# Optimization experiments

Hardware: AMD Instinct MI355X
Metric: run time of the kernel (lower is better)

Reference implementation:

```python
"""Two layers of a hybrid diffusion / flow-matching backbone over latent tokens.

Each layer: adaLN-modulated RMSNorm -> one combined input projection whose columns feed
(A) a bidirectional RG-LRU branch (centred depthwise conv, forward + backward real-gated
linear recurrences with separate gate/decay parameters, GeLU gate branch) and
(B) a multi-scale PoolFormer branch (four channel groups, centred windows 2/4/8/16,
mean minus token, per-group linear map, per-channel scale), plus two per-channel sigmoid
branch gates. Each branch is projected to D_MODEL, gated, summed, then one output projection.
Then an adaLN-modulated squared-ReLU MLP. Context tokens pass through the same weights,
modulated by c_ctx, and see only context; latent recurrences start from the final context
state of their direction. One final RMSNorm on the latent stream.

Inputs: x (B, SEQ, D), c (B, D), ctx (B, CTX_LEN, D), c_ctx (D,), per-layer parameters
stacked on a leading DEPTH axis. Output: (B, SEQ, D).
"""
import jax, jax.numpy as jnp
from jax import lax

D_MODEL = 1024
BATCH = 4
SEQ = 4096
DEPTH = 2

GRID_W = 64
CTX_LEN = 256
D_LRU = 1024
LRU_HEADS = 16
LRU_HEAD_DIM = D_LRU // LRU_HEADS
CONV_WIDTH = 4
CONV_PAD = (2, 1)
LRU_C = 8.0
D_POOL = 512
POOL_WINDOWS = (2, 4, 8, 16)
POOL_GROUP = D_POOL // len(POOL_WINDOWS)
D_FF = 4 * D_MODEL
N_BRANCH = 2
D_IN = 2 * D_LRU + D_POOL + N_BRANCH * D_MODEL
IN_SPLITS = (D_LRU, 2 * D_LRU, 2 * D_LRU + D_POOL)
N_MOD = 6
EPS = 1e-6


def rms_norm(x, g):
    xf = x.astype(jnp.float32)
    y = xf * lax.rsqrt(jnp.mean(xf * xf, axis=-1, keepdims=True) + EPS)
    return (y * g.astype(jnp.float32)).astype(x.dtype)


def modulate(x, g, shift, scale):
    return rms_norm(x, g) * (1.0 + scale[:, None, :]) + shift[:, None, :]


def depthwise_conv(u, w, b):
    y = lax.conv_general_dilated(
        u, w[:, None, :].astype(u.dtype), window_strides=(1,), padding=[CONV_PAD],
        dimension_numbers=('NWC', 'WIO', 'NWC'), feature_group_count=u.shape[-1])
    return y + b


def rglru_coeffs(uc, w_r, b_r, w_i, b_i, lam):
    bsz, L, _ = uc.shape
    uh = uc.reshape(bsz, L, LRU_HEADS, LRU_HEAD_DIM)
    r = jax.nn.sigmoid(jnp.einsum('blhd,hde->blhe', uh, w_r).reshape(bsz, L, D_LRU) + b_r)
    i = jax.nn.sigmoid(jnp.einsum('blhd,hde->blhe', uh, w_i).reshape(bsz, L, D_LRU) + b_i)
    log_a = -LRU_C * r.astype(jnp.float32) * jax.nn.softplus(-lam.astype(jnp.float32))
    a = jnp.exp(log_a)
    b = jnp.sqrt(-jnp.expm1(2.0 * log_a)) * (i * uc).astype(jnp.float32)
    return a, b


def linear_scan(a, b, h0, reverse):
    if reverse:
        a, b = jnp.flip(a, axis=1), jnp.flip(b, axis=1)
    b = b.at[:, 0].add(a[:, 0] * h0)

    def combine(e1, e2):
        a1, b1 = e1
        a2, b2 = e2
        return a1 * a2, a2 * b1 + b2

    _, h = lax.associative_scan(combine, (a, b), axis=1)
    if reverse:
        h = jnp.flip(h, axis=1)
    return h


def rglru_bidirectional(u_lat, u_ctx, conv_w, conv_b, w_r, b_r, w_i, b_i, lam):
    uc_l = depthwise_conv(u_lat, conv_w, conv_b)
    uc_c = depthwise_conv(u_ctx, conv_w, conv_b)
    h0 = jnp.zeros((u_ctx.shape[0], D_LRU), jnp.float32)
    out_l = jnp.zeros(uc_l.shape, jnp.float32)
    out_c = jnp.zeros(uc_c.shape, jnp.float32)
    for d, rev in enumerate((False, True)):
        a_c, b_c = rglru_coeffs(uc_c, w_r[d], b_r[d], w_i[d], b_i[d], lam[d])
        h_c = linear_scan(a_c, b_c, h0, rev)
        h_final = h_c[:, 0] if rev else h_c[:, -1]
        a_l, b_l = rglru_coeffs(uc_l, w_r[d], b_r[d], w_i[d], b_i[d], lam[d])
        out_l = out_l + linear_scan(a_l, b_l, h_final, rev)
        out_c = out_c + h_c
    return out_l.astype(u_lat.dtype), out_c.astype(u_ctx.dtype)


def pool_mixer(p, pool_w, pool_scale):
    L = p.shape[-2]
    pf = p.astype(jnp.float32)
    cs = jnp.concatenate([jnp.zeros_like(pf[..., :1, :]), jnp.cumsum(pf, axis=-2)], axis=-2)
    t = jnp.arange(L)
    groups = []
    for gi, w in enumerate(POOL_WINDOWS):
        sl = slice(gi * POOL_GROUP, (gi + 1) * POOL_GROUP)
        lo = jnp.clip(t - w // 2, 0, L)
        hi = jnp.clip(t + w - w // 2, 0, L)
        csg = cs[..., sl]
        mean = (jnp.take(csg, hi, axis=-2) - jnp.take(csg, lo, axis=-2)) / (hi - lo).astype(jnp.float32)[:, None]
        groups.append(mean - pf[..., sl])
    m = jnp.stack(groups, axis=-2)
    y = jnp.einsum('bnlgc,gce->bnlge', m.astype(p.dtype), pool_w)
    return y.reshape(p.shape) * pool_scale


def branch_merge(h_lru, g, p_mixed, gt, w_lru_out, w_pool_out, w_o):
    lru_out = (h_lru * jax.nn.gelu(g)) @ w_lru_out
    pool_out = p_mixed @ w_pool_out
    g_lru, g_pool = jnp.split(jax.nn.sigmoid(gt), N_BRANCH, axis=-1)
    return (g_lru * lru_out + g_pool * pool_out) @ w_o


def sq_relu_mlp(h, w1, w2):
    return jnp.square(jax.nn.relu(h @ w1)) @ w2


def setup_inputs(seed: int = 0) -> dict:
    key = jax.random.key(seed)
    ks = jax.random.split(key, 24)
    f32 = jnp.float32
    D, L_ = D_MODEL, DEPTH

    def nrm(k, shape, scale):
        return jax.random.normal(k, shape, f32) * scale

    u = jax.random.uniform(ks[15], (L_, 2, D_LRU), f32, minval=0.9, maxval=0.999)
    return {
        "x": nrm(ks[0], (BATCH, SEQ, D), 1.0),
        "c": nrm(ks[1], (BATCH, D), 1.0),
        "ctx": nrm(ks[2], (BATCH, CTX_LEN, D), 1.0),
        "c_ctx": nrm(ks[3], (D,), 1.0),
        "w_ada": nrm(ks[4], (L_, D, N_MOD * D), 0.5 * D ** -0.5),
        "b_ada": nrm(ks[5], (L_, N_MOD * D), 0.02),
        "norm1_g": 1.0 + nrm(ks[6], (L_, D), 0.05),
        "norm2_g": 1.0 + nrm(ks[7], (L_, D), 0.05),
        "w_in": nrm(ks[8], (L_, D, D_IN), D ** -0.5),
        "conv_w": nrm(ks[9], (L_, CONV_WIDTH, D_LRU), CONV_WIDTH ** -0.5),
        "conv_b": nrm(ks[10], (L_, D_LRU), 0.02),
        "lru_w_r": nrm(ks[11], (L_, 2, LRU_HEADS, LRU_HEAD_DIM, LRU_HEAD_DIM), LRU_HEAD_DIM ** -0.5),
        "lru_b_r": nrm(ks[12], (L_, 2, D_LRU), 0.02),
        "lru_w_i": nrm(ks[13], (L_, 2, LRU_HEADS, LRU_HEAD_DIM, LRU_HEAD_DIM), LRU_HEAD_DIM ** -0.5),
        "lru_b_i": nrm(ks[14], (L_, 2, D_LRU), 0.02),
        "lru_lambda": jnp.log(u) - jnp.log1p(-u),
        "w_lru_out": nrm(ks[16], (L_, D_LRU, D), D_LRU ** -0.5),
        "pool_w": nrm(ks[17], (L_, len(POOL_WINDOWS), POOL_GROUP, POOL_GROUP), POOL_GROUP ** -0.5),
        "pool_scale": 1.0 + nrm(ks[18], (L_, D_POOL), 0.1),
        "w_pool_out": nrm(ks[19], (L_, D_POOL, D), D_POOL ** -0.5),
        "w_o": nrm(ks[20], (L_, D, D), D ** -0.5),
        "mlp_w1": nrm(ks[21], (L_, D, D_FF), D ** -0.5),
        "mlp_w2": nrm(ks[22], (L_, D_FF, D), D_FF ** -0.5),
        "final_g": 1.0 + nrm(ks[23], (D,), 0.05),
    }


def reference(x, c, ctx, c_ctx, w_ada, b_ada, norm1_g, norm2_g, w_in, conv_w, conv_b,
              lru_w_r, lru_b_r, lru_w_i, lru_b_i, lru_lambda, w_lru_out, pool_w, pool_scale,
              w_pool_out, w_o, mlp_w1, mlp_w2, final_g):
    bsz, seq, _ = x.shape
    rows = seq // GRID_W
    silu_c = jax.nn.silu(c)
    silu_cc = jax.nn.silu(c_ctx)[None]
    for l in range(DEPTH):
        last = l == DEPTH - 1
        shift1, scale1, gate1, shift2, scale2, gate2 = jnp.split(silu_c @ w_ada[l] + b_ada[l], N_MOD, axis=-1)
        cshift1, cscale1, cgate1, cshift2, cscale2, cgate2 = jnp.split(silu_cc @ w_ada[l] + b_ada[l], N_MOD, axis=-1)

        h_l = modulate(x, norm1_g[l], shift1, scale1)
        h_c = modulate(ctx, norm1_g[l], cshift1, cscale1)
        u_l, g_l, p_l, gt_l = jnp.split(h_l @ w_in[l], IN_SPLITS, axis=-1)
        if last:
            u_c = h_c @ w_in[l][:, :D_LRU]
        else:
            u_c, g_c, p_c, gt_c = jnp.split(h_c @ w_in[l], IN_SPLITS, axis=-1)
        hl_lru, hc_lru = rglru_bidirectional(u_l, u_c, conv_w[l], conv_b[l], lru_w_r[l], lru_b_r[l],
                                             lru_w_i[l], lru_b_i[l], lru_lambda[l])
        pm_l = pool_mixer(p_l.reshape(bsz, rows, GRID_W, D_POOL), pool_w[l], pool_scale[l]).reshape(bsz, seq, D_POOL)
        y_l = branch_merge(hl_lru, g_l, pm_l, gt_l, w_lru_out[l], w_pool_out[l], w_o[l])
        x = x + gate1[:, None, :] * y_l
        x = x + gate2[:, None, :] * sq_relu_mlp(modulate(x, norm2_g[l], shift2, scale2), mlp_w1[l], mlp_w2[l])

        if not last:
            pm_c = pool_mixer(p_c[:, None], pool_w[l], pool_scale[l])[:, 0]
            y_c = branch_merge(hc_lru, g_c, pm_c, gt_c, w_lru_out[l], w_pool_out[l], w_o[l])
            ctx = ctx + cgate1[:, None, :] * y_c
            ctx = ctx + cgate2[:, None, :] * sq_relu_mlp(modulate(ctx, norm2_g[l], cshift2, cscale2), mlp_w1[l], mlp_w2[l])
    return rms_norm(x, final_g)
```

## Files before the change

kernel.hip:

```cpp
#include <hip/hip_runtime.h>
#include <hip/hip_cooperative_groups.h>
#include <cstdio>
#include <cstdint>
namespace cg = cooperative_groups;
#ifndef MK_PER_PHASE
#define MK_PER_PHASE 0
#endif
__device__ __forceinline__ int opaque_tid() { int t = threadIdx.x; asm volatile("" : "+v"(t) : : "memory"); return t; }
namespace pg8 {
#define PG8_LAS __attribute__((address_space(3)))
typedef unsigned short bf16_t;
typedef short bf16x8 __attribute__((ext_vector_type(8)));
typedef float f32x4 __attribute__((ext_vector_type(4)));
typedef unsigned u32x4 __attribute__((ext_vector_type(4)));
constexpr int BM = 256, BK = 64, HALF = 128, HTB = HALF * BK * 2  , STAGE_BYTES = 8 * HTB, NXCD = 8, WGM = 8;

__host__ __device__ __forceinline__ int lds_byte(int r, int c) { const int st = (r >> 4) * 2 + (c >> 5), rr = r & 15, cc = c & 31, ob = rr * 64 + cc * 2; return st * 1024 + (ob ^ (((ob >> 9) & 1) << 5)); }
__host__ __device__ __forceinline__ void stage_rc(int b, int& R, int& C) { const int st = b / 1024, sb = b % 1024, swz = sb ^ (((sb >> 9) & 1) << 5); R = (st >> 1) * 16 + swz / 64; C = (st & 1) * 32 + (swz % 64) / 2; }
__host__ __device__ __forceinline__ int perm32(int rho) { const int n = rho >> 4, i = rho & 15; return 8 * (i >> 2) + 4 * n + (i & 3); }

struct Unit { int pm, pn, kb, ks; };
struct Gemm { const bf16_t* A; const bf16_t* Bt; int M, N, K, ld; };

struct StaticOrder {
// ... 174 lines not shown
        if (wr == 1) PG8_BAR;
        PG8_WAIT_V(4); PG8_BAR;
        PG8_STAGE(PG8_SB(1, 0), cB + kstep, voffB); PG8_STAGE(PG8_SA(1, 0), cA + kstep, voffA); PG8_STAGE(PG8_SB(1, 1), cB + hstep + kstep, voffB);
        PG8_WAIT_V(6); PG8_BAR;
    }
    for (;;) {
        const bool has_next = S.next(ui + 1, nxt);
        const char* nA = has_next ? (const char*)g.A + (size_t)nxt.pm * tstep + (size_t)nxt.kb * 2 : cA; const char* nB = has_next ? (const char*)g.Bt + (size_t)nxt.pn * tstep + (size_t)nxt.kb * 2 : cB;
        for (int t = 0; t < nt; t += 2) {
            const bool last = (t == nt - 2);
            const char* a1 = cA + (size_t)(t + 1) * kstep;
            const char* a2 = last ? nA : cA + (size_t)(t + 2) * kstep; const char* b2 = last ? nB : cB + (size_t)(t + 2) * kstep;
            const char* a3 = a2 + kstep; const char* b3 = b2 + kstep;
            if (last && has_next) S.a_ready(nxt);
            if constexpr (SP2) {
            PG8_LDB(B0, 0, 0); PG8_LDB(B1, 0, 1); PG8_SCHED; PG8_LDA(At, 0, 0); PG8_STAGE(PG8_SA(1, 1), a1 + hstep, voffA);
            PG8_WAIT_V(8); PG8_WAIT_L(0); PG8_BAR; PG8_MMA(0, 0, At, B0); PG8_MMA(0, 1, At, B1); PG8_BAR; PG8_SCHED;
            PG8_LDA(At, 0, 1); PG8_STAGE(PG8_SB(0, 0), b2, voffB); PG8_STAGE(PG8_SB(0, 1), b2 + hstep, voffB); PG8_STAGE(PG8_SA(0, 0), a2, voffA);
            PG8_WAIT_V(8); PG8_WAIT_L(0); PG8_BAR; PG8_MMA(1, 0, At, B0); PG8_MMA(1, 1, At, B1); PG8_BAR; PG8_SCHED;
            PG8_LDB(B0, 1, 0); PG8_LDB(B1, 1, 1); PG8_SCHED; PG8_LDA(At, 1, 0); PG8_STAGE(PG8_SA(0, 1), a2 + hstep, voffA);
            PG8_WAIT_V(8); PG8_WAIT_L(0); PG8_BAR; PG8_MMA(0, 0, At, B0); PG8_MMA(0, 1, At, B1); PG8_BAR; PG8_SCHED;
            PG8_LDA(At, 1, 1); PG8_STAGE(PG8_SB(1, 0), b3, voffB); PG8_STAGE(PG8_SB(1, 1), b3 + hstep, voffB); PG8_STAGE(PG8_SA(1, 0), a3, voffA);
            PG8_WAIT_V(8); PG8_WAIT_L(0); PG8_BAR; PG8_MMA(1, 0, At, B0); PG8_MMA(1, 1, At, B1); PG8_BAR; PG8_SCHED;
            } else {
            PG8_LDB(B0, 0, 0); PG8_SCHED; PG8_LDA(At, 0, 0); PG8_STAGE(PG8_SA(1, 1), a1 + hstep, voffA);
            PG8_WAIT_L(8); PG8_BAR; PG8_WAIT_L(0); PG8_MMA(0, 0, At, B0); PG8_BAR; PG8_SCHED;
            PG8_LDB(B1, 0, 1); PG8_STAGE(PG8_SB(0, 0), b2, voffB);
            PG8_BAR; PG8_WAIT_L(0); PG8_MMA(0, 1, At, B1); PG8_BAR;
            PG8_LDA(At, 0, 1); PG8_STAGE(PG8_SA(0, 0), a2, voffA);
            PG8_BAR; PG8_WAIT_L(0); PG8_MMA(1, 0, At, B0); PG8_BAR; PG8_SCHED;
            PG8_STAGE(PG8_SB(0, 1), b2 + hstep, voffB);
            PG8_WAIT_V(6); PG8_BAR; PG8_MMA(1, 1, At, B1); PG8_BAR;
            PG8_LDB(B0, 1, 0); PG8_SCHED; PG8_LDA(At, 1, 0); PG8_STAGE(PG8_SA(0, 1), a2 + hstep, voffA);
            PG8_WAIT_L(8); PG8_BAR; PG8_WAIT_L(0); PG8_MMA(0, 0, At, B0); PG8_BAR; PG8_SCHED;
            PG8_LDB(B1, 1, 1); PG8_STAGE(PG8_SB(1, 0), b3, voffB);
            PG8_BAR; PG8_WAIT_L(0); PG8_MMA(0, 1, At, B1); PG8_BAR;
            PG8_LDA(At, 1, 1); PG8_STAGE(PG8_SA(1, 0), a3, voffA);
            PG8_BAR; PG8_WAIT_L(0); PG8_MMA(1, 0, At, B0); PG8_BAR; PG8_SCHED;
            PG8_STAGE(PG8_SB(1, 1), b3 + hstep, voffB);
            PG8_WAIT_V(6); PG8_BAR; PG8_MMA(1, 1, At, B1); PG8_BAR;
            }
        }
        if constexpr (ALIGN_EPI) { if (wr == 0) PG8_BAR; }
        if constexpr (!Epi::AFTER_DRAIN) { E(acc, cur, wr, wc, fr, fq); S.done(cur); }
        if (!has_next) break;
#pragma unroll
        for (int a = 0; a < 2; ++a)
#pragma unroll
            for (int b = 0; b < 2; ++b)
#pragma unroll
                for (int m = 0; m < 4; ++m)
#pragma unroll
                    for (int n = 0; n < 2; ++n) acc[a][b][m][n] = (f32x4){0.f, 0.f, 0.f, 0.f};
        cur = nxt; cA = nA; cB = nB; ++ui;
        if constexpr (ALIGN_EPI) { if (wr == 1) PG8_BAR; }
    }
    PG8_WAIT_V(0);
    if constexpr (!ALIGN_EPI) { if (wr == 0) PG8_BAR; }
    PG8_BAR;
    if constexpr (Epi::AFTER_DRAIN) { E.fused(acc, cur, wr, wc, fr, fq, lds, wid, lane); S.done(cur); }
#undef PG8_SA
#undef PG8_SB
#undef PG8_STAGE
#undef PG8_LDA
#undef PG8_LDB
#undef PG8_MMA
#undef PG8_WAIT_V
#undef PG8_WAIT_L
#undef PG8_BAR
#undef PG8_SCHED
}
}
constexpr int D = 1024, NB = 4, SEQ = 4096, CTX = 256, DEPTH = 2;
constexpr int ML = NB * SEQ, MC = NB * CTX, MT = ML + MC;
constexpr int D_IN = 4608, D_POOL = 512, D_FF = 4096, MODW = 6 * D;
constexpr int TCH = 64;
constexpr int NSUB = TCH / 32, NCL = SEQ / TCH, NCC = CTX / TCH, NLAT = NB * NCL * 16, NCTX = NB * NCC * 16;
constexpr int NQ = NCC + NCL;
constexpr float EPS = 1e-6f;
constexpr size_t MiB = 1u << 20;
constexpr size_t WS_MOD = 0;
constexpr size_t WS_BAR = 256 * 1024;
constexpr size_t WS_SUMM = 244 * MiB;
constexpr size_t WS_CARRY = WS_SUMM + (size_t)NB * 2 * NQ * 2 * 1024 * 4;
constexpr size_t WS_XC = 4 * MiB;
constexpr size_t WS_WIN = 8 * MiB, WS_WLO = 17 * MiB, WS_WPO = 19 * MiB, WS_WO = 20 * MiB, WS_W1 = 22 * MiB, WS_W2 = 30 * MiB;
constexpr size_t WS_GW = 38 * MiB;
constexpr size_t WS_PW = 39 * MiB;
constexpr size_t WS_H = 40 * MiB;
constexpr size_t WS_U = 74 * MiB;
constexpr size_t WS_G = 108 * MiB;
constexpr size_t WS_P = 142 * MiB;
constexpr size_t WS_GT = 159 * MiB;
constexpr size_t WS_PM = 227 * MiB;
constexpr size_t WS_SLAB3 = WS_G;
constexpr size_t WS_SLAB5 = 210 * MiB;
constexpr size_t WS_F = WS_U;
constexpr size_t WS_END = 256 * MiB;
static_assert(WS_CARRY + (size_t)NB * 2 * NQ * 1024 * 4 <= 256 * MiB, "ws map (tail)");
static_assert(WS_F + (size_t)MT * D_FF * 2 <= WS_PM && WS_H + (size_t)MT * D * 2 <= WS_U && WS_GT + (size_t)MT * 2048 * 2 <= WS_PM, "ws map");
constexpr int LDS_BYTES = 8 * 19456 + 256, MISC_OFF = 8 * 19456;

#define LAS __attribute__((address_space(3)))
typedef unsigned short bf16;
typedef unsigned u32x4 __attribute__((ext_vector_type(4)));
typedef unsigned u32x2 __attribute__((ext_vector_type(2)));
typedef float f32x4 __attribute__((ext_vector_type(4)));
typedef float f32x16 __attribute__((ext_vector_type(16)));
typedef short bf16x8 __attribute__((ext_vector_type(8)));
using pg8::cvt_pk_bf16; using pg8::bf_lo; using pg8::bf_hi; using pg8::sigm;

struct Args { const float* in[24]; float* out; unsigned char* ws; int lo, hi; };
enum { I_X = 0, I_C, I_CTX, I_CCTX, I_WADA, I_BADA, I_N1G, I_N2G, I_WIN, I_CONVW, I_CONVB, I_WR, I_BR, I_WI, I_BI, I_LAM, I_WLO, I_POOLW, I_POOLS, I_WPO, I_WO, I_W1, I_W2, I_FG };

__device__ __forceinline__ float wave_sum(float v) {
#pragma unroll
    for (int o = 1; o < 64; o <<= 1) v += __shfl_xor(v, o);
    return v;
}
__device__ __forceinline__ float gelu_tanh(float x) { const float z = 0.7978845608f * (x + 0.044715f * x * x * x); const float e = __expf(2.f * z); return 0.5f * x * (2.f - 2.f * __builtin_amdgcn_rcpf(e + 1.f)); }

__device__ __forceinline__ void mod_item(const Args& a, LAS unsigned char* lds, int item) {
    const int tid = opaque_tid(), l = item / 96, cb = item % 96, cq = tid & 15, kg = tid >> 4;
    LAS float* s = (LAS float*)lds;
    LAS float* part = (LAS float*)(lds + 20480);
    const float* c = a.in[I_C]; const float* cc = a.in[I_CCTX];
    for (int i = tid; i < 5120; i += 512) { const int r = i >> 10, k = i & 1023; const float v = r < 4 ? c[r * 1024 + k] : cc[k]; s[i] = v * sigm(v); }
    __syncthreads();
    const float* W = a.in[I_WADA] + (size_t)l * D * MODW + cb * 64 + cq * 4;
    float acc[5][4];
#pragma unroll
    for (int r = 0; r < 5; ++r)
#pragma unroll
        for (int j = 0; j < 4; ++j) acc[r][j] = 0.f;
#pragma unroll 8
    for (int kk = 0; kk < 32; ++kk) { const int k = kg * 32 + kk; const f32x4 w = *(const f32x4*)(W + (size_t)k * MODW);
#pragma unroll
        for (int r = 0; r < 5; ++r) { const float sv = s[r * 1024 + k];
#pragma unroll
            for (int j = 0; j < 4; ++j) acc[r][j] += sv * w[j]; } }
#pragma unroll
    for (int r = 0; r < 5; ++r)
#pragma unroll
        for (int j = 0; j < 4; ++j) part[(kg * 5 + r) * 64 + cq * 4 + j] = acc[r][j];
    __syncthreads();
    if (tid < 320) { const int r = tid >> 6, col = tid & 63; float t = 0.f;
#pragma unroll 8
        for (int g = 0; g < 32; ++g) t += part[(g * 5 + r) * 64 + col];
        ((float*)(a.ws + WS_MOD))[(size_t)(l * 5 + r) * MODW + cb * 64 + col] = t + a.in[I_BADA][l * MODW + cb * 64 + col]; }
    __syncthreads();
}
__device__ __forceinline__ void transpose_item(const float* W, int K, int N, bf16* WT, LAS float* scr, int item, int lane) {
    const int nblk = N / 32, kb = item / nblk, nb = item % nblk, k0 = 64 * kb, n0 = 32 * nb;
#pragma unroll 8
    for (int i = 0; i < 32; ++i) { const int kk = 2 * i + (lane >> 5); scr[kk * 33 + (lane & 31)] = W[(size_t)(k0 + kk) * N + n0 + (lane & 31)]; }
    asm volatile("s_waitcnt lgkmcnt(0)" ::: "memory");
    const int c = lane & 7;
#pragma unroll
    for (int j = 0; j < 4; ++j) { const int n = (lane >> 3) + 8 * j; const LAS float* s = scr + (8 * c) * 33 + n;
        u32x4 o; o.x = cvt_pk_bf16(s[0 * 33], s[1 * 33]); o.y = cvt_pk_bf16(s[2 * 33], s[3 * 33]); o.z = cvt_pk_bf16(s[4 * 33], s[5 * 33]); o.w = cvt_pk_bf16(s[6 * 33], s[7 * 33]);
        *(u32x4*)(WT + (size_t)(n0 + n) * K + k0 + 8 * c) = o; }
    asm volatile("s_waitcnt lgkmcnt(0)" ::: "memory");
}
__device__ __forceinline__ void convert_big(const Args& a, LAS unsigned char* lds, int l, int gw, int NGW, int wave, int lane) {
    LAS float* scr = (LAS float*)(lds + wave * 16384);
    constexpr int I_IN = (D / 64) * (D_IN / 32), I_LO = (D / 64) * (D / 32), I_PO = (D_POOL / 64) * (D / 32), I_O = I_LO, I_1 = (D / 64) * (D_FF / 32), I_2 = (D_FF / 64) * (D / 32);
    constexpr int NIT = I_IN + I_LO + I_PO + I_O + I_1 + I_2;
    unsigned char* ws = a.ws;
    for (int it = gw; it < NIT; it += NGW) { int r = it;
        if (r < I_IN) { transpose_item(a.in[I_WIN] + (size_t)l * D * D_IN, D, D_IN, (bf16*)(ws + WS_WIN), scr, r, lane); continue; } r -= I_IN;
        if (r < I_LO) { transpose_item(a.in[I_WLO] + (size_t)l * D * D, D, D, (bf16*)(ws + WS_WLO), scr, r, lane); continue; } r -= I_LO;
        if (r < I_PO) { transpose_item(a.in[I_WPO] + (size_t)l * D_POOL * D, D_POOL, D, (bf16*)(ws + WS_WPO), scr, r, lane); continue; } r -= I_PO;
        if (r < I_O) { transpose_item(a.in[I_WO] + (size_t)l * D * D, D, D, (bf16*)(ws + WS_WO), scr, r, lane); continue; } r -= I_O;
        if (r < I_1) { transpose_item(a.in[I_W1] + (size_t)l * D * D_FF, D, D_FF, (bf16*)(ws + WS_W1), scr, r, lane); continue; } r -= I_1;
        transpose_item(a.in[I_W2] + (size_t)l * D_FF * D, D_FF, D, (bf16*)(ws + WS_W2), scr, r, lane); }
}
__device__ __forceinline__ void convert_small(const Args& a, LAS unsigned char* lds, int gw, int NGW, int wave, int lane) {
    LAS float* scr = (LAS float*)(lds + wave * 16384);
    for (int it = gw; it < 256 + 64; it += NGW) {
        if (it < 256) { const int mi = it >> 1, sub = it & 1, h = mi & 15, ri = (mi >> 4) & 1, ld = mi >> 5;
            const float* src = a.in[ri ? I_WI : I_WR] + ((size_t)ld * 16 + h) * 4096;
            transpose_item(src, 64, 64, (bf16*)(a.ws + WS_GW) + ((size_t)(ld * 2 + ri) * 16 + h) * 4096, scr, sub, lane); }
        else { const int r = it - 256, mi = r >> 3, sub = r & 7;
            transpose_item(a.in[I_POOLW] + (size_t)mi * 16384, 128, 128, (bf16*)(a.ws + WS_PW) + (size_t)mi * 16384, scr, sub, lane); }
    }
}
__device__ __forceinline__ void norm_rows(const float* xl, const float* xc, bf16* H, const float* gvec, const float* mod  , int shift_i, int scale_i, int nrows, int gw, int NGW, int lane,
                                          const float* slab = nullptr, const float* sgate = nullptr, float* xcw = nullptr) {
    for (int m = gw; m < nrows; m += NGW) {
        const float* xr = m < ML ? xl + (size_t)m * D : xc + (size_t)(m - ML) * D; const int r = m < ML ? (m >> 12) : 4;
        const f32x4* x4 = (const f32x4*)xr + lane; f32x4 v[4]; float ss = 0.f;
#pragma unroll
        for (int j = 0; j < 4; ++j) v[j] = x4[64 * j];
        if (slab != nullptr && m >= ML) {
            const f32x4* s4 = (const f32x4*)(slab + (size_t)(m - ML) * D) + lane; const f32x4* g4s = (const f32x4*)sgate + lane;
#pragma unroll
            for (int j = 0; j < 4; ++j) { const f32x4 t = (s4[64 * j] + s4[64 * j + 262144]) + (s4[64 * j + 2 * 262144] + s4[64 * j + 3 * 262144]); v[j] = v[j] + g4s[64 * j] * t; }
            if (xcw != nullptr) { f32x4* w4 = (f32x4*)(xcw + (size_t)(m - ML) * D) + lane;
#pragma unroll
                for (int j = 0; j < 4; ++j) w4[64 * j] = v[j]; } }
#pragma unroll
        for (int j = 0; j < 4; ++j) ss += (v[j].x * v[j].x + v[j].y * v[j].y) + (v[j].z * v[j].z + v[j].w * v[j].w);
        const float rstd = 1.0f / sqrtf(wave_sum(ss) * (1.f / D) + EPS);
        const f32x4* g4 = (const f32x4*)gvec + lane; const f32x4* sc4 = (const f32x4*)(mod + (size_t)r * MODW + scale_i * D) + lane; const f32x4* sh4 = (const f32x4*)(mod + (size_t)r * MODW + shift_i * D) + lane;
        u32x2* o = (u32x2*)(H + (size_t)m * D) + lane;
#pragma unroll
        for (int j = 0; j < 4; ++j) { const f32x4 h = v[j] * rstd * g4[64 * j] * (1.0f + sc4[64 * j]) + sh4[64 * j]; u32x2 w; w.x = cvt_pk_bf16(h.x, h.y); w.y = cvt_pk_bf16(h.z, h.w); o[64 * j] = w; }
    }
}
__device__ __forceinline__ void final_rows(float* x, const float* gvec, int gw, int NGW, int lane) {
    for (int m = gw; m < ML; m += NGW) {
        f32x4* x4 = (f32x4*)(x + (size_t)m * D) + lane; f32x4 v[4]; float ss = 0.f;
#pragma unroll
        for (int j = 0; j < 4; ++j) { v[j] = x4[64 * j]; ss += (v[j].x * v[j].x + v[j].y * v[j].y) + (v[j].z * v[j].z + v[j].w * v[j].w); }
        const float rstd = 1.0f / sqrtf(wave_sum(ss) * (1.f / D) + EPS);
        const f32x4* g4 = (const f32x4*)gvec + lane;
#pragma unroll
        for (int j = 0; j < 4; ++j) x4[64 * j] = v[j] * rstd * g4[64 * j];
    }
}
constexpr int SCW_WAVE = 19456, SCW_TILE = 17664;
constexpr int SCW_WAVE_OLD = 18432;
template <bool PASSB, int DIR>
__device__ __forceinline__ void scan_sweep(const Args& a, LAS unsigned char* wl, int l, int b, int q, int h, int seqbase, int L, int t0, int lane, unsigned (&st)[NSUB][16]) {
    const int l31 = lane & 31, lh = lane >> 5, ld = l * 2 + DIR;
    const bf16* U = (const bf16*)(a.ws + WS_U) + (size_t)seqbase * D + h * 64 + lh * 8;
    const LAS float* cwl = (const LAS float*)(wl + 16384);
    { const bf16* g0 = (const bf16*)(a.ws + WS_GW) + (size_t)((ld * 2 + 0) * 16 + h) * 4096; const bf16* g1 = (const bf16*)(a.ws + WS_GW) + (size_t)((ld * 2 + 1) * 16 + h) * 4096;
      u32x4 v0[8], v1[8];
#pragma unroll
      for (int p = 0; p < 8; ++p) { v0[p] = *(const u32x4*)(g0 + (p * 64 + lane) * 8); v1[p] = *(const u32x4*)(g1 + (p * 64 + lane) * 8); }
#pragma unroll
      for (int p = 0; p < 8; ++p) { const int piece = p * 64 + lane, row = piece >> 3, c = piece & 7, off = row * 128 + ((c ^ (row & 7)) * 16);
          *(LAS u32x4*)(wl + off) = v0[p]; *(LAS u32x4*)(wl + 8192 + off) = v1[p]; } }
    float brr[2], bii[2], sp[2], s[2], AT[2];
#pragma unroll
    for (int nb = 0; nb < 2; ++nb) { const int ch = h * 64 + nb * 32 + l31;
        brr[nb] = -1.44269504f * a.in[I_BR][ld * D + ch]; bii[nb] = -1.44269504f * a.in[I_BI][ld * D + ch];
        const float lam = a.in[I_LAM][ld * D + ch]; sp[nb] = (-8.0f * 1.44269504f) * (fmaxf(-lam, 0.f) + log1pf(__expf(-fabsf(lam))));
        AT[nb] = 1.f; s[nb] = PASSB ? ((const float*)(a.ws + WS_CARRY))[(size_t)((b * 2 + DIR) * NQ + q) * 1024 + ch] : 0.f; }
    asm volatile("s_waitcnt lgkmcnt(0)" ::: "memory"); __builtin_amdgcn_wave_barrier();
    u32x4 ur[4][4];
#define LOADU(tokv) do { _Pragma("unroll") for (int j_ = 0; j_ < 4; ++j_) { const int tc_ = min(max((tokv) - 2 + j_, 0), L - 1); \
        _Pragma("unroll") for (int ks_ = 0; ks_ < 4; ++ks_) ur[ks_][j_] = *(const u32x4*)(U + (size_t)tc_ * D + ks_ * 16); } } while (0)
#ifndef SCAN_PREFETCH
#define SCAN_PREFETCH 0
#endif
    if (SCAN_PREFETCH) LOADU(t0 + (DIR ? (NSUB - 1) * 32 : 0) + l31);
#pragma unroll 1
    for (int k = 0; k < NSUB; ++k) {
        const int tsub = t0 + (DIR ? NSUB - 1 - k : k) * 32, tok = tsub + l31;
        bf16x8 af[4];
        if (!SCAN_PREFETCH) { LOADU(tok); __builtin_amdgcn_sched_barrier(0); }
#pragma unroll
        for (int ks = 0; ks < 4; ++ks) { const int c0 = ks * 16 + lh * 8;
            f32x4 u0 = *(const LAS f32x4*)(cwl + 256 + c0), u1 = *(const LAS f32x4*)(cwl + 256 + c0 + 4);
#pragma unroll
            for (int j = 0; j < 4; ++j) { const int tt = tok - 2 + j; const bool ok = (tt >= 0 && tt < L); u32x4 uv = ur[ks][j];
                uv.x = ok ? uv.x : 0u; uv.y = ok ? uv.y : 0u; uv.z = ok ? uv.z : 0u; uv.w = ok ? uv.w : 0u;
                const f32x4 w0 = *(const LAS f32x4*)(cwl + j * 64 + c0), w1 = *(const LAS f32x4*)(cwl + j * 64 + c0 + 4);
                u0.x = fmaf(w0.x, bf_lo(uv.x), u0.x); u0.y = fmaf(w0.y, bf_hi(uv.x), u0.y); u0.z = fmaf(w0.z, bf_lo(uv.y), u0.z); u0.w = fmaf(w0.w, bf_hi(uv.y), u0.w);
                u1.x = fmaf(w1.x, bf_lo(uv.z), u1.x); u1.y = fmaf(w1.y, bf_hi(uv.z), u1.y); u1.z = fmaf(w1.z, bf_lo(uv.w), u1.z); u1.w = fmaf(w1.w, bf_hi(uv.w), u1.w); }
            u32x4 o; o.x = cvt_pk_bf16(u0.x, u0.y); o.y = cvt_pk_bf16(u0.z, u0.w); o.z = cvt_pk_bf16(u1.x, u1.y); o.w = cvt_pk_bf16(u1.z, u1.w);
            af[ks] = __builtin_bit_cast(bf16x8, o); }
        __builtin_amdgcn_sched_barrier(0);
        if (SCAN_PREFETCH) { const int kn = k < NSUB - 1 ? k + 1 : k; LOADU(t0 + (DIR ? NSUB - 1 - kn : kn) * 32 + l31); }
        __builtin_amdgcn_sched_barrier(0);
        unsigned cur[16];
        if (PASSB && DIR == 1) {
#pragma unroll
            for (int i = 0; i < 16; ++i) { cur[i] = st[0][i];
#pragma unroll
                for (int d = 0; d + 1 < NSUB; ++d) st[d][i] = st[d + 1][i]; } }
        float gall[2][16]; unsigned outp[2][8];
        LAS unsigned char* tile = wl + SCW_TILE; const int r8 = lane >> 3, c8 = lane & 7;
        if (PASSB && DIR == 1) {
            const bf16* Grow = (const bf16*)(a.ws + WS_G) + (size_t)(seqbase + tsub + r8) * D + h * 64 + c8 * 8;
            u32x4 gq[4];
#pragma unroll
            for (int gi = 0; gi < 4; ++gi) gq[gi] = *(const u32x4*)(Grow + (size_t)(8 * gi) * D);
#pragma unroll
            for (int gi = 0; gi < 4; ++gi) { *(LAS u32x4*)(tile + r8 * 128 + c8 * 16) = gq[gi];
#pragma unroll
                for (int nb2 = 0; nb2 < 2; ++nb2)
#pragma unroll
                    for (int j = 0; j < 4; ++j) gall[nb2][4 * gi + j] = __uint_as_float((unsigned)(*(const LAS unsigned short*)(tile + (4 * lh + j) * 128 + (nb2 * 32 + l31) * 2)) << 16); } }
#pragma unroll
        for (int nb = 0; nb < 2; ++nb) {
            __builtin_amdgcn_sched_barrier(0);
            const size_t cbase = (size_t)(seqbase + tsub + 4 * lh) * D + h * 64 + nb * 32 + l31;
            bf16* HL = (bf16*)(a.ws + WS_H) + cbase; const bf16* Gp = (const bf16*)(a.ws + WS_G) + cbase;
            float hfv[16], gv[16];
            if (PASSB && DIR == 1) {
#pragma unroll
                for (int reg = 0; reg < 16; ++reg) { gv[reg] = gall[nb][reg];
                    hfv[reg] = (reg & 1) ? bf_hi(cur[nb * 8 + (reg >> 1)]) : bf_lo(cur[nb * 8 + (reg >> 1)]); } }
            f32x16 ar, ai, au;
#pragma unroll
            for (int i = 0; i < 16; ++i) { ar[i] = 0.f; ai[i] = 0.f; au[i] = 0.f; }
            const int row = nb * 32 + l31;
#pragma unroll
            for (int ks = 0; ks < 4; ++ks) {
                const int idx = row - (ks * 16 + lh * 8);
                const unsigned one = (idx >= 0 && idx < 8) ? (0x3F80u << ((idx & 1) * 16)) : 0u; const int dw = idx >> 1;
                u32x4 idv; idv.x = dw == 0 ? one : 0u; idv.y = dw == 1 ? one : 0u; idv.z = dw == 2 ? one : 0u; idv.w = dw == 3 ? one : 0u;
                const int woff = row * 128 + (((ks * 2 + lh) ^ (row & 7)) * 16);
                const bf16x8 wr = *(const LAS bf16x8*)(wl + woff), wi = *(const LAS bf16x8*)(wl + 8192 + woff);
                ar = __builtin_amdgcn_mfma_f32_32x32x16_bf16(af[ks], wr, ar, 0, 0, 0);
                ai = __builtin_amdgcn_mfma_f32_32x32x16_bf16(af[ks], wi, ai, 0, 0, 0);
                if ((ks >> 1) == nb) au = __builtin_amdgcn_mfma_f32_32x32x16_bf16(af[ks], __builtin_bit_cast(bf16x8, idv), au, 0, 0, 0); }
#pragma unroll
            for (int reg = 0; reg < 16; ++reg) {
                const float r = __builtin_amdgcn_rcpf(1.0f + __builtin_amdgcn_exp2f(fmaf(ar[reg], -1.44269504f, brr[nb])));
                const float ig = __builtin_amdgcn_rcpf(1.0f + __builtin_amdgcn_exp2f(fmaf(ai[reg], -1.44269504f, bii[nb])));
                float rs = r * sp[nb]; asm volatile("" : "+v"(rs));
                const float av = __builtin_amdgcn_exp2f(rs); float om = fmaf(-av, av, 1.0f); asm volatile("" : "+v"(om));
                float bq = (__builtin_amdgcn_sqrtf(om) * ig) * au[reg]; asm volatile("" : "+v"(bq));
                ar[reg] = av; ai[reg] = bq; }
            float gA[4], gB[4], pA[4], pB[4], sIn[4];
#pragma unroll
            for (int gi = 0; gi < 4; ++gi) { const int j0 = DIR ? 3 : 0; float A = ar[4 * gi + j0], B = ai[4 * gi + j0];
#pragma unroll
                for (int jj = 1; jj < 4; ++jj) { const int j = DIR ? 3 - jj : jj; B = ar[4 * gi + j] * B + ai[4 * gi + j]; A *= ar[4 * gi + j]; }
                gA[gi] = A; gB[gi] = B; }
#pragma unroll
            for (int gi = 0; gi < 4; ++gi) { pA[gi] = __shfl_xor(gA[gi], 32); pB[gi] = __shfl_xor(gB[gi], 32); sIn[gi] = 0.f; }
            float st = s[nb];
#pragma unroll
            for (int g = 0; g < 8; ++g) { const int gg = DIR ? 7 - g : g, gi = gg >> 1; const bool own = (lh == (gg & 1));
                const float Ag = own ? gA[gi] : pA[gi], Bg = own ? gB[gi] : pB[gi];
                sIn[gi] = own ? st : sIn[gi]; st = Ag * st + Bg; if (!PASSB) AT[nb] *= Ag; }
            s[nb] = st;
            if (PASSB) {
#pragma unroll
                for (int gi = 0; gi < 4; ++gi) { float hc = sIn[gi];
#pragma unroll
                    for (int jj = 0; jj < 4; ++jj) { const int j = DIR ? 3 - jj : jj, reg = 4 * gi + j; hc = ar[reg] * hc + ai[reg];
                        const size_t o = (size_t)(8 * gi + j) * D;
                        if (DIR == 0) ar[reg] = hc;
                        else ar[reg] = (hfv[reg] + hc) * gelu_tanh(gv[reg]); } }
#pragma unroll
                for (int p = 0; p < 8; ++p) { const unsigned pk = cvt_pk_bf16(ar[2 * p], ar[2 * p + 1]); if (DIR == 0) cur[nb * 8 + p] = pk; else outp[nb][p] = pk; }
            }
        }
        if (PASSB && DIR == 0) {
#pragma unroll
            for (int i = 0; i < 16; ++i) {
#pragma unroll
                for (int d = NSUB - 1; d > 0; --d) st[d][i] = st[d - 1][i];
                st[0][i] = cur[i]; } }
        if (PASSB && DIR == 1) {
            bf16* HLrow = (bf16*)(a.ws + WS_H) + (size_t)(seqbase + tsub + r8) * D + h * 64 + c8 * 8;
#pragma unroll
            for (int gi = 0; gi < 4; ++gi) {
#pragma unroll
                for (int nb2 = 0; nb2 < 2; ++nb2)
#pragma unroll
                    for (int j = 0; j < 4; ++j) { const unsigned pk = outp[nb2][2 * gi + (j >> 1)];
                        *(LAS unsigned short*)(tile + (4 * lh + j) * 128 + (nb2 * 32 + l31) * 2) = (unsigned short)((j & 1) ? (pk >> 16) : (pk & 0xffffu)); }
                const u32x4 row = *(const LAS u32x4*)(tile + r8 * 128 + c8 * 16);
                *(u32x4*)(HLrow + (size_t)(8 * gi) * D) = row; } }
    }
#undef LOADU
    if (!PASSB) {
#pragma unroll
        for (int nb = 0; nb < 2; ++nb) { float* sm = (float*)(a.ws + WS_SUMM) + ((size_t)((b * 2 + DIR) * NQ + q) * 2) * 1024 + h * 64 + nb * 32 + l31;
            if (lh == 0) { sm[0] = AT[nb]; sm[1024] = s[nb]; } }
    }
    asm volatile("s_waitcnt lgkmcnt(0)" ::: "memory"); __builtin_amdgcn_wave_barrier();
}
template <bool PASSB>
__device__ __forceinline__ void scan_task(const Args& a, LAS unsigned char* lds, int l, int item, int wave, int lane) {
    int b, chunk, h, seqbase, L, q;
    if (item < NLAT) { b = item / (NCL * 16); const int rem = item % (NCL * 16); chunk = rem >> 4; h = rem & 15; seqbase = b * SEQ; L = SEQ; q = NCC + chunk; }
    else { const int it = item - NLAT; b = it / (NCC * 16); const int rem = it % (NCC * 16); chunk = rem >> 4; h = rem & 15; seqbase = ML + b * CTX; L = CTX; q = chunk; }
    LAS unsigned char* wl = lds + wave * SCW_WAVE; LAS float* cwl = (LAS float*)(wl + 16384);
    { const float* cw = a.in[I_CONVW] + (size_t)l * 4 * D + h * 64;
#pragma unroll
      for (int j = 0; j < 4; ++j) cwl[j * 64 + lane] = cw[j * D + lane];
      cwl[256 + lane] = a.in[I_CONVB][l * D + h * 64 + lane]; }
    unsigned st[NSUB][16];
#pragma unroll
    for (int d = 0; d < NSUB; ++d)
#pragma unroll
        for (int i = 0; i < 16; ++i) st[d][i] = 0u;
    scan_sweep<PASSB, 0>(a, wl, l, b, q, h, seqbase, L, chunk * TCH, lane, st);
    scan_sweep<PASSB, 1>(a, wl, l, b, q, h, seqbase, L, chunk * TCH, lane, st);
}
__device__ __forceinline__ void carry_phase(const Args& a) {
    const float* sm = (const float*)(a.ws + WS_SUMM); float* cr = (float*)(a.ws + WS_CARRY);
    const int tid = opaque_tid();
    for (int idx = blockIdx.x * 64 + tid; tid < 64 && idx < NB * 2 * 1024; idx += gridDim.x * 64) {
        const int chn = idx & 1023, bd = idx >> 10, dir = bd & 1;
        const float* s0 = sm + (size_t)bd * NQ * 2048 + chn; float* c0 = cr + (size_t)bd * NQ * 1024 + chn;
        float hs = 0.f;
#pragma unroll 2
        for (int k = 0; k < NQ; ++k) { int q;
            if (dir == 0) q = k; else q = (k < NCC) ? NCC - 1 - k : (NQ - 1 - (k - NCC));
            c0[(size_t)q * 1024] = hs; hs = s0[(size_t)q * 2048] * hs + s0[(size_t)q * 2048 + 1024]; }
    }
}
constexpr int PL_PF = 0  , PL_MB = 40960  , PL_MROW = 272;
__device__ __forceinline__ void pool_item(const Args& a, LAS unsigned char* lds, int l, int item) {
    const int tid = opaque_tid(), lane = tid & 63, wave = __builtin_amdgcn_readfirstlane(tid >> 6);
    int g, R0, L, t0;
    if (item < 1024) { g = item & 3; R0 = (item >> 2) * 64; L = 64; t0 = 0; }
    else { const int it = item - 1024; g = it & 3; const int blk = (it >> 2) & 3, b = it >> 4; R0 = ML + b * CTX; L = CTX; t0 = blk * 64; }
    const bf16* P = (const bf16*)(a.ws + WS_P); LAS float* pf = (LAS float*)(lds + PL_PF);
    { u32x4 v[3];
#pragma unroll
      for (int i = 0; i < 3; ++i) { const int idx = min(tid + 512 * i, 1279), row = idx >> 4, c8 = (idx & 15) * 8, tt = t0 - 8 + row, tc = min(max(tt, 0), L - 1);
          v[i] = *(const u32x4*)(P + (size_t)(R0 + tc) * D_POOL + g * 128 + c8);
          const bool ok = (tt == tc); v[i].x = ok ? v[i].x : 0u; v[i].y = ok ? v[i].y : 0u; v[i].z = ok ? v[i].z : 0u; v[i].w = ok ? v[i].w : 0u; }
#pragma unroll
      for (int i = 0; i < 3; ++i) { const int idx = tid + 512 * i, row = idx >> 4, c8 = (idx & 15) * 8;
          if (idx < 1280) { *(LAS f32x4*)(pf + row * 128 + c8) = (f32x4){bf_lo(v[i].x), bf_hi(v[i].x), bf_lo(v[i].y), bf_hi(v[i].y)}; *(LAS f32x4*)(pf + row * 128 + c8 + 4) = (f32x4){bf_lo(v[i].z), bf_hi(v[i].z), bf_lo(v[i].w), bf_hi(v[i].w)}; } } }
    __syncthreads();
    { const int c = tid & 127, tq = tid >> 7, hw = 1 << g;
      const LAS float* pc = pf + c; const int tb = tq * 16; float s = 0.f;
#pragma unroll
      for (int u = 0; u < 16; ++u) { const int r = min(tb + 8 - hw + u, tb + 8 + hw - 1); const float v = pc[r * 128]; s += (u < 2 * hw) ? v : 0.f; }
#pragma unroll
      for (int k = 0; k < 16; ++k) { const int t = tb + k, tt = t0 + t; const int cnt = min(tt + hw, L) - max(tt - hw, 0);
          const float mval = s * __builtin_amdgcn_rcpf((float)cnt) - pc[(t + 8) * 128];
          *(LAS unsigned short*)(lds + PL_MB + t * PL_MROW + c * 2) = (unsigned short)cvt_pk_bf16(mval, 0.f);
          if (k < 15) s += pc[(t + 8 + hw) * 128] - pc[(t + 8 - hw) * 128]; } }
    __syncthreads();
    { const int mblk = wave & 1, nblk = wave >> 1, l31 = lane & 31, lh = lane >> 5, e = nblk * 32 + l31;
      const bf16* pw = (const bf16*)(a.ws + WS_PW) + ((size_t)(l * 4 + g) * 128 + e) * 128 + lh * 8;
      f32x16 acc;
#pragma unroll
      for (int i = 0; i < 16; ++i) acc[i] = 0.f;
#pragma unroll
      for (int ks = 0; ks < 8; ++ks) { const bf16x8 af = *(const LAS bf16x8*)(lds + PL_MB + (mblk * 32 + l31) * PL_MROW + (ks * 16 + lh * 8) * 2); const bf16x8 bw = *(const bf16x8*)(pw + ks * 16);
          acc = __builtin_amdgcn_mfma_f32_32x32x16_bf16(af, bw, acc, 0, 0, 0); }
      const float scl = a.in[I_POOLS][l * D_POOL + g * 128 + e];
      LAS unsigned short* ot = (LAS unsigned short*)(lds + PL_PF);
#pragma unroll
      for (int reg = 0; reg < 16; ++reg) { const int t = mblk * 32 + (reg & 3) + 8 * (reg >> 2) + 4 * lh; ot[t * 128 + e] = (unsigned short)cvt_pk_bf16(acc[reg] * scl, 0.f); } }
    __syncthreads();
    { bf16* PM = (bf16*)(a.ws + WS_PM) + (size_t)(R0 + t0) * D_POOL + g * 128;
#pragma unroll
      for (int i = 0; i < 2; ++i) { const int idx = tid + 512 * i, row = idx >> 4, c16 = idx & 15;
          *(u32x4*)(PM + (size_t)row * D_POOL + c16 * 8) = *(const LAS u32x4*)(lds + PL_PF + row * 256 + c16 * 16); } }
    __syncthreads();
}
#define XB_TMO      128
#define XB_XCNT(j)  (256  + 64 * (j))
#define XB_XSUB(j)  (1280 + 64 * (j))
#define XB_XGEN(j)  (2304 + 64 * (j))
#define XB_TOP      3328
#define XB_TOPGEN   3392
#define XCD_BAR_WORDS 3456
#define XB_SPIN_CAP (1u << 18)

__device__ __forceinline__ unsigned xb_ld(unsigned* p)              { return __hip_atomic_load(p, __ATOMIC_RELAXED, __HIP_MEMORY_SCOPE_AGENT); }
__device__ __forceinline__ unsigned xb_add(unsigned* p, unsigned v) { return __hip_atomic_fetch_add(p, v, __ATOMIC_RELAXED, __HIP_MEMORY_SCOPE_AGENT); }
__device__ __forceinline__ unsigned xb_xcc_id() { return (unsigned)__builtin_amdgcn_s_getreg((3 << 11) | 20) & 0xFu; }
#define XB_SPIN(cond, bar) do { unsigned _sp = 0; while (cond) { __builtin_amdgcn_s_sleep(1); \
    if ((++_sp & 255u) == 0u) { if (xb_ld(&(bar)[XB_TMO])) break; if (_sp > XB_SPIN_CAP) { atomicAdd(&(bar)[XB_TMO], 1u); break; } } } } while (0)

struct XcdBarrier {
    unsigned* bar; unsigned x;
    volatile LAS unsigned* st;
};

__device__ __forceinline__ XcdBarrier xcd_barrier_post(unsigned* bar, volatile LAS unsigned* st) {
    XcdBarrier b; b.bar = bar; b.x = xb_xcc_id(); b.st = st;
    if (threadIdx.x == 0) (void)xb_add(&bar[XB_XCNT(b.x)], 1u);
    return b;
}
__device__ __forceinline__ void xcd_barrier_complete(unsigned* bar, unsigned x, unsigned& nloc, unsigned& nx) {
    const unsigned G = gridDim.x * gridDim.y * gridDim.z;
    unsigned sum, cnt, mine, sp = 0u;
    for (;;) {
        sum = 0u; cnt = 0u; mine = 0u;
#pragma unroll
        for (unsigned j = 0; j < 16; ++j) { const unsigned c = xb_ld(&bar[XB_XCNT(j)]); sum += c; cnt += (c > 0u) ? 1u : 0u; mine = (j == x) ? c : mine; }
        if (sum == G) break;
        __builtin_amdgcn_s_sleep(1);
        if ((++sp & 255u) == 0u) { if (xb_ld(&bar[XB_TMO])) break; if (sp > XB_SPIN_CAP) { atomicAdd(&bar[XB_TMO], 1u); break; } }
    }
    nloc = mine > 0u ? mine : 1u; nx = cnt > 0u ? cnt : 1u;
}

__device__ __forceinline__ void xcd_barrier(const XcdBarrier& b) {
    asm volatile("s_waitcnt vmcnt(0)" ::: "memory");
    __syncthreads();
    if (threadIdx.x == 0) {
        unsigned* bar = b.bar;
        __builtin_amdgcn_s_waitcnt(0);
        unsigned nloc = b.st[0], nx = b.st[1];
        if (nloc == 0u) { xcd_barrier_complete(bar, b.x, nloc, nx); b.st[0] = nloc; b.st[1] = nx; }
        const unsigned old = xb_add(&bar[XB_XSUB(b.x)], 1u);
        const unsigned gen = old / nloc;
        if (old + 1u == (gen + 1u) * nloc) {
            __builtin_amdgcn_fence(__ATOMIC_RELEASE, "agent");
            asm volatile("s_waitcnt vmcnt(0)" ::: "memory");
            const unsigned og = xb_add(&bar[XB_TOP], 1u);
            const unsigned tg = og / nx;
            if (og + 1u == (tg + 1u) * nx) xb_add(&bar[XB_TOPGEN], 1u);
            else XB_SPIN(xb_ld(&bar[XB_TOPGEN]) == tg, bar);
            __builtin_amdgcn_fence(__ATOMIC_ACQUIRE, "agent");
            xb_add(&bar[XB_XGEN(b.x)], 1u);
            asm volatile("s_waitcnt vmcnt(0)" ::: "memory");
        } else {
            XB_SPIN(xb_ld(&bar[XB_XGEN(b.x)]) == gen, bar);
            __builtin_amdgcn_fence(__ATOMIC_ACQUIRE, "agent");
            asm volatile("s_waitcnt vmcnt(0)" ::: "memory");
        }
    }
    __syncthreads();
}

constexpr int NPHASE = 22;
__global__ void __launch_bounds__(512, 2) mk_fwd(Args a) {
    extern __shared__ __attribute__((aligned(16))) unsigned char lds_raw[];
    LAS unsigned char* lds = (LAS unsigned char*)lds_raw;
    cg::grid_group grid = cg::this_grid();
    volatile LAS unsigned* MISC = (volatile LAS unsigned*)(lds + MISC_OFF);
    if (threadIdx.x < 64) MISC[threadIdx.x] = 0u;
    __syncthreads();
    XcdBarrier xbar; xbar.bar = (unsigned*)(a.ws + WS_BAR); xbar.x = 0; xbar.st = MISC + 8;
    if (a.hi - a.lo > 1) xbar = xcd_barrier_post((unsigned*)(a.ws + WS_BAR), MISC + 8);
    const int G = gridDim.x, bx = blockIdx.x, NGW = G * 8;
#define WL() const int tid_ = opaque_tid(), lane = tid_ & 63, wave = __builtin_amdgcn_readfirstlane(tid_ >> 6), gw = bx * 8 + wave
    const int lo = a.lo, hi = a.hi;
    unsigned char* ws = a.ws;
    float* MOD = (float*)(ws + WS_MOD); float* XC = (float*)(ws + WS_XC);
    bf16* Hb = (bf16*)(ws + WS_H); bf16* Ub = (bf16*)(ws + WS_U); bf16* Gb = (bf16*)(ws + WS_G); bf16* Pb = (bf16*)(ws + WS_P); bf16* GTb = (bf16*)(ws + WS_GT); bf16* PMb = (bf16*)(ws + WS_PM); bf16* Fb = (bf16*)(ws + WS_F);
#ifndef PH_MASK
#define PH_MASK 0xfff
#endif
#define IN(k) (lo <= (k) && (k) < hi)
#define ON(b) ((PH_MASK >> (b)) & 1)
#ifndef REP_MASK
#define REP_MASK 0
#endif
#define REPS(b) for (int rep_ = 0; rep_ < 1 + ((REP_MASK >> (b)) & 1); ++rep_)
#ifndef SYNC_REP
#define SYNC_REP 1
#endif
#define SEAM(k) do { if (IN(k) && IN((k) + 1)) for (int sr_ = 0; sr_ < SYNC_REP; ++sr_) { if (a.hi < 0) grid.sync(); xcd_barrier(xbar); } } while (0)
    if (ON(0) && IN(0)) REPS(0) {
        for (int it = bx; it < 192; it += G) mod_item(a, lds, it);
        WL();
        convert_small(a, lds, gw, NGW, wave, lane);
        convert_big(a, lds, 0, gw, NGW, wave, lane);
    }
    SEAM(0);
#pragma unroll 1
    for (int l = 0; l < DEPTH; ++l) {
// ... 100 lines not shown
```

Baseline: 1.742 ms.

## Vectorise transposes, prefetch norm rows, cache conv outputs across scan sweeps, batch carry loads

The weight transpose now reads float4 vectors instead of scalar loads. Row-norm and final-norm loops software-prefetch the next row into registers. The backward scan sweep reuses conv results held in a register stack from the forward sweep instead of reloading and recomputing them, at the cost of many more live registers and possible occupancy loss or spills. The carry phase loads batches of 17 summaries before running the serial recurrence, which hides load latency.

```diff
diff --git a/kernel.hip b/kernel.hip
--- a/kernel.hip
+++ b/kernel.hip
@@ -350,8 +350,11 @@
 }
 __device__ __forceinline__ void transpose_item(const float* W, int K, int N, bf16* WT, LAS float* scr, int item, int lane) {
     const int nblk = N / 32, kb = item / nblk, nb = item % nblk, k0 = 64 * kb, n0 = 32 * nb;
-#pragma unroll 8
-    for (int i = 0; i < 32; ++i) { const int kk = 2 * i + (lane >> 5); scr[kk * 33 + (lane & 31)] = W[(size_t)(k0 + kk) * N + n0 + (lane & 31)]; }
+    f32x4 v[8];
+#pragma unroll
+    for (int i = 0; i < 8; ++i) v[i] = *(const f32x4*)(W + (size_t)(k0 + 8 * i + (lane >> 3)) * N + n0 + 4 * (lane & 7));
+#pragma unroll
+    for (int i = 0; i < 8; ++i) { LAS float* d = scr + (8 * i + (lane >> 3)) * 33 + 4 * (lane & 7); d[0] = v[i].x; d[1] = v[i].y; d[2] = v[i].z; d[3] = v[i].w; }
     asm volatile("s_waitcnt lgkmcnt(0)" ::: "memory");
     const int c = lane & 7;
 #pragma unroll
@@ -385,11 +388,18 @@
 }
 __device__ __forceinline__ void norm_rows(const float* xl, const float* xc, bf16* H, const float* gvec, const float* mod  , int shift_i, int scale_i, int nrows, int gw, int NGW, int lane,
                                           const float* slab = nullptr, const float* sgate = nullptr, float* xcw = nullptr) {
+    f32x4 vn[4];
+    { const int mc = min(gw, nrows - 1); const f32x4* x4 = (const f32x4*)(mc < ML ? xl + (size_t)mc * D : xc + (size_t)(mc - ML) * D) + lane;
+#pragma unroll
+      for (int j = 0; j < 4; ++j) vn[j] = x4[64 * j]; }
     for (int m = gw; m < nrows; m += NGW) {
-        const float* xr = m < ML ? xl + (size_t)m * D : xc + (size_t)(m - ML) * D; const int r = m < ML ? (m >> 12) : 4;
-        const f32x4* x4 = (const f32x4*)xr + lane; f32x4 v[4]; float ss = 0.f;
-#pragma unroll
-        for (int j = 0; j < 4; ++j) v[j] = x4[64 * j];
+        const int r = m < ML ? (m >> 12) : 4;
+        f32x4 v[4]; float ss = 0.f;
+#pragma unroll
+        for (int j = 0; j < 4; ++j) v[j] = vn[j];
+        { const int mc = min(m + NGW, nrows - 1); const f32x4* x4 = (const f32x4*)(mc < ML ? xl + (size_t)mc * D : xc + (size_t)(mc - ML) * D) + lane;
+#pragma unroll
+          for (int j = 0; j < 4; ++j) vn[j] = x4[64 * j]; }
         if (slab != nullptr && m >= ML) {
             const f32x4* s4 = (const f32x4*)(slab + (size_t)(m - ML) * D) + lane; const f32x4* g4s = (const f32x4*)sgate + lane;
 #pragma unroll
@@ -407,10 +417,17 @@
     }
 }
 __device__ __forceinline__ void final_rows(float* x, const float* gvec, int gw, int NGW, int lane) {
+    f32x4 vn[4];
+    { const f32x4* xq = (const f32x4*)(x + (size_t)min(gw, ML - 1) * D) + lane;
+#pragma unroll
+      for (int j = 0; j < 4; ++j) vn[j] = xq[64 * j]; }
     for (int m = gw; m < ML; m += NGW) {
         f32x4* x4 = (f32x4*)(x + (size_t)m * D) + lane; f32x4 v[4]; float ss = 0.f;
 #pragma unroll
-        for (int j = 0; j < 4; ++j) { v[j] = x4[64 * j]; ss += (v[j].x * v[j].x + v[j].y * v[j].y) + (v[j].z * v[j].z + v[j].w * v[j].w); }
+        for (int j = 0; j < 4; ++j) { v[j] = vn[j]; ss += (v[j].x * v[j].x + v[j].y * v[j].y) + (v[j].z * v[j].z + v[j].w * v[j].w); }
+        { const f32x4* xq = (const f32x4*)(x + (size_t)min(m + NGW, ML - 1) * D) + lane;
+#pragma unroll
+          for (int j = 0; j < 4; ++j) vn[j] = xq[64 * j]; }
         const float rstd = 1.0f / sqrtf(wave_sum(ss) * (1.f / D) + EPS);
         const f32x4* g4 = (const f32x4*)gvec + lane;
 #pragma unroll
@@ -419,8 +436,12 @@
 }
 constexpr int SCW_WAVE = 19456, SCW_TILE = 17664;
 constexpr int SCW_WAVE_OLD = 18432;
+#ifndef AF_STACK
+#define AF_STACK 1
+#endif
 template <bool PASSB, int DIR>
-__device__ __forceinline__ void scan_sweep(const Args& a, LAS unsigned char* wl, int l, int b, int q, int h, int seqbase, int L, int t0, int lane, unsigned (&st)[NSUB][16]) {
+__device__ __forceinline__ void scan_sweep(const Args& a, LAS unsigned char* wl, int l, int b, int q, int h, int seqbase, int L, int t0, int lane, unsigned (&st)[NSUB][16], unsigned (&afs)[NSUB][16]) {
+    constexpr bool AFS = (AF_STACK != 0);
     const int l31 = lane & 31, lh = lane >> 5, ld = l * 2 + DIR;
     const bf16* U = (const bf16*)(a.ws + WS_U) + (size_t)seqbase * D + h * 64 + lh * 8;
     const LAS float* cwl = (const LAS float*)(wl + 16384);
@@ -449,6 +470,14 @@
     for (int k = 0; k < NSUB; ++k) {
         const int tsub = t0 + (DIR ? NSUB - 1 - k : k) * 32, tok = tsub + l31;
         bf16x8 af[4];
+        if (AFS && DIR == 1) {
+#pragma unroll
+            for (int ks = 0; ks < 4; ++ks) { u32x4 o; o.x = afs[0][4 * ks]; o.y = afs[0][4 * ks + 1]; o.z = afs[0][4 * ks + 2]; o.w = afs[0][4 * ks + 3]; af[ks] = __builtin_bit_cast(bf16x8, o); }
+#pragma unroll
+            for (int i = 0; i < 16; ++i)
+#pragma unroll
+                for (int d = 0; d + 1 < NSUB; ++d) afs[d][i] = afs[d + 1][i];
+        } else {
         if (!SCAN_PREFETCH) { LOADU(tok); __builtin_amdgcn_sched_barrier(0); }
 #pragma unroll
         for (int ks = 0; ks < 4; ++ks) { const int c0 = ks * 16 + lh * 8;
@@ -460,7 +489,12 @@
                 u0.x = fmaf(w0.x, bf_lo(uv.x), u0.x); u0.y = fmaf(w0.y, bf_hi(uv.x), u0.y); u0.z = fmaf(w0.z, bf_lo(uv.y), u0.z); u0.w = fmaf(w0.w, bf_hi(uv.y), u0.w);
                 u1.x = fmaf(w1.x, bf_lo(uv.z), u1.x); u1.y = fmaf(w1.y, bf_hi(uv.z), u1.y); u1.z = fmaf(w1.z, bf_lo(uv.w), u1.z); u1.w = fmaf(w1.w, bf_hi(uv.w), u1.w); }
             u32x4 o; o.x = cvt_pk_bf16(u0.x, u0.y); o.y = cvt_pk_bf16(u0.z, u0.w); o.z = cvt_pk_bf16(u1.x, u1.y); o.w = cvt_pk_bf16(u1.z, u1.w);
-            af[ks] = __builtin_bit_cast(bf16x8, o); }
+            af[ks] = __builtin_bit_cast(bf16x8, o);
+            if (AFS) {
+#pragma unroll
+                for (int d = NSUB - 1; d > 0; --d) { afs[d][4 * ks] = afs[d - 1][4 * ks]; afs[d][4 * ks + 1] = afs[d - 1][4 * ks + 1]; afs[d][4 * ks + 2] = afs[d - 1][4 * ks + 2]; afs[d][4 * ks + 3] = afs[d - 1][4 * ks + 3]; }
+                afs[0][4 * ks] = o.x; afs[0][4 * ks + 1] = o.y; afs[0][4 * ks + 2] = o.z; afs[0][4 * ks + 3] = o.w; } }
+        }
         __builtin_amdgcn_sched_barrier(0);
         if (SCAN_PREFETCH) { const int kn = k < NSUB - 1 ? k + 1 : k; LOADU(t0 + (DIR ? NSUB - 1 - kn : kn) * 32 + l31); }
         __builtin_amdgcn_sched_barrier(0);
@@ -582,20 +616,30 @@
     for (int d = 0; d < NSUB; ++d)
 #pragma unroll
         for (int i = 0; i < 16; ++i) st[d][i] = 0u;
-    scan_sweep<PASSB, 0>(a, wl, l, b, q, h, seqbase, L, chunk * TCH, lane, st);
-    scan_sweep<PASSB, 1>(a, wl, l, b, q, h, seqbase, L, chunk * TCH, lane, st);
+    unsigned afs[NSUB][16];
+#pragma unroll
+    for (int d = 0; d < NSUB; ++d)
+#pragma unroll
+        for (int i = 0; i < 16; ++i) afs[d][i] = 0u;
+    scan_sweep<PASSB, 0>(a, wl, l, b, q, h, seqbase, L, chunk * TCH, lane, st, afs);
+    scan_sweep<PASSB, 1>(a, wl, l, b, q, h, seqbase, L, chunk * TCH, lane, st, afs);
 }
 __device__ __forceinline__ void carry_phase(const Args& a) {
     const float* sm = (const float*)(a.ws + WS_SUMM); float* cr = (float*)(a.ws + WS_CARRY);
     const int tid = opaque_tid();
+    static_assert(NQ % 17 == 0, "carry batches");
     for (int idx = blockIdx.x * 64 + tid; tid < 64 && idx < NB * 2 * 1024; idx += gridDim.x * 64) {
         const int chn = idx & 1023, bd = idx >> 10, dir = bd & 1;
         const float* s0 = sm + (size_t)bd * NQ * 2048 + chn; float* c0 = cr + (size_t)bd * NQ * 1024 + chn;
         float hs = 0.f;
-#pragma unroll 2
-        for (int k = 0; k < NQ; ++k) { int q;
-            if (dir == 0) q = k; else q = (k < NCC) ? NCC - 1 - k : (NQ - 1 - (k - NCC));
-            c0[(size_t)q * 1024] = hs; hs = s0[(size_t)q * 2048] * hs + s0[(size_t)q * 2048 + 1024]; }
+#pragma unroll 1
+        for (int k0 = 0; k0 < NQ; k0 += 17) { float va[17], vb[17];
+#pragma unroll
+            for (int i = 0; i < 17; ++i) { const int k = k0 + i; const int q = (dir == 0) ? k : ((k < NCC) ? NCC - 1 - k : (NQ - 1 - (k - NCC)));
+                va[i] = s0[(size_t)q * 2048]; vb[i] = s0[(size_t)q * 2048 + 1024]; }
+#pragma unroll
+            for (int i = 0; i < 17; ++i) { const int k = k0 + i; const int q = (dir == 0) ? k : ((k < NCC) ? NCC - 1 - k : (NQ - 1 - (k - NCC)));
+                c0[(size_t)q * 1024] = hs; hs = va[i] * hs + vb[i]; } }
     }
 }
 constexpr int PL_PF = 0  , PL_MB = 40960  , PL_MROW = 272;
```

Result: faster. 1.664 ms (-4.5%).
